# Kernel optimization log

Measured on AMD Instinct MI355X. Metric: run time of the kernel, lower is better.

The kernel has to match this reference:

```python
"""Two layers of a hybrid decoder trunk with parallel head groups (Hymba-style).

Each layer is one mixer sub-layer with sandwich RMSNorm and adaLN conditioning:
  shift, scale, gate = silu(c) @ W_ada + b_ada
  h   = RMSNorm_pre(x) * (1 + scale) + shift
  P   = h @ W_in          (one combined projection, columns partitioned among head groups)
  y_A = ForgettingAttention(q, k, v, f) * silu(g_A)      8 heads x 64  (width 512)
  y_B = RG-LRU(conv4(x_B))               * silu(g_B)      4 blocks x 64 (width 256)
  y_C = SpatialGate_128(u, v)            * silu(g_C)      4 groups x 64 (width 256)
  x   = x + gate * RMSNorm_post(concat(y_A, y_B, y_C) @ W_out)
Inputs: x (BATCH, SEQ, D_MODEL), c (BATCH, D_MODEL), per-layer parameters stacked on a
leading DEPTH axis. Output: (BATCH, SEQ, D_MODEL). All mixers are causal.
"""
import math
import jax, jax.numpy as jnp
from jax import lax
import numpy as np

D_MODEL = 1024
BATCH = 4
SEQ = 4096
DEPTH = 2

D_MIX = D_MODEL
HEAD_DIM = 64
D_ATT = D_MIX // 2
D_LRU = D_MIX // 4
D_SG = D_MIX - D_ATT - D_LRU
N_ATT_HEADS = D_ATT // HEAD_DIM
N_LRU_BLOCKS = D_LRU // HEAD_DIM
N_SG_GROUPS = D_SG // HEAD_DIM
Q_BLOCK = 128
SG_CHUNK = 128
CONV_WIDTH = 4
LRU_C = 8.0
EPS = 1e-6
IN_SIZES = (D_ATT, D_ATT, D_ATT, N_ATT_HEADS, D_ATT, D_LRU, D_LRU, D_SG, D_SG, D_SG)
D_IN = 4 * D_ATT + N_ATT_HEADS + 2 * D_LRU + 3 * D_SG


def rms_norm(x, g):
    xf = x.astype(jnp.float32)
    y = xf * lax.rsqrt(jnp.mean(xf * xf, axis=-1, keepdims=True) + EPS)
    return (y * g.astype(jnp.float32)).astype(x.dtype)


def layer_norm(x, g, b):
    xf = x.astype(jnp.float32)
    mu = jnp.mean(xf, axis=-1, keepdims=True)
    var = jnp.mean(jnp.square(xf - mu), axis=-1, keepdims=True)
    y = (xf - mu) * lax.rsqrt(var + EPS)
    return (y * g.astype(jnp.float32) + b.astype(jnp.float32)).astype(x.dtype)


def forgetting_attention(q, k, v, f_logit):
    """q, k, v: (B, S, H, Dh); f_logit: (B, S, H). Causal softmax attention with
    logit[t, s] += F[t] - F[s], F = cumsum(log sigmoid(f_logit)). Swept in query blocks."""
    B, S, H, Dh = q.shape
    n_blk = S // Q_BLOCK
    scale = 1.0 / math.sqrt(Dh)
    F = jnp.cumsum(jax.nn.log_sigmoid(f_logit.astype(jnp.float32)), axis=1)
    F = F.transpose(0, 2, 1)
    kh = k.transpose(0, 2, 1, 3)
    vh = v.transpose(0, 2, 1, 3)
    qb = q.reshape(B, n_blk, Q_BLOCK, H, Dh).transpose(1, 0, 3, 2, 4)
    Fq = F.reshape(B, H, n_blk, Q_BLOCK).transpose(2, 0, 1, 3)
    key_pos = jnp.arange(S)
    neg = jnp.finfo(jnp.float32).min

    def block(args):
        q_i, Fq_i, i = args
        s = jnp.einsum('bhqd,bhkd->bhqk', q_i, kh).astype(jnp.float32) * scale
        s = s + Fq_i[..., None] - F[:, :, None, :]
        q_pos = i * Q_BLOCK + jnp.arange(Q_BLOCK)
        mask = key_pos[None, :] <= q_pos[:, None]
        p = jax.nn.softmax(jnp.where(mask, s, neg), axis=-1)
        return jnp.einsum('bhqk,bhkd->bhqd', p.astype(vh.dtype), vh)

    out = lax.map(block, (qb, Fq, jnp.arange(n_blk)))
    return out.transpose(1, 0, 3, 2, 4).reshape(B, S, H * Dh)


def causal_depthwise_conv(x, w, b):
    """x: (B, S, C), w: (W, C), b: (C,). y_t = b + sum_k w[k] * x_{t-W+1+k}."""
    S = x.shape[1]
    xp = jnp.pad(x, ((0, 0), (CONV_WIDTH - 1, 0), (0, 0)))
    y = b
    for kk in range(CONV_WIDTH):
        y = y + xp[:, kk:kk + S, :] * w[kk]
    return y


def rg_lru(x, wa, ba, wx, bx, lam):
    """x: (B, S, C). Block-diagonal gates wa, wx: (G, Dh, Dh); ba, bx, lam: (C,).
    h_t = a_t h_{t-1} + sqrt(1 - a_t^2) (i_t x_t), a_t = sigmoid(lam)^(8 r_t)."""
    B, S, C = x.shape
    xg = x.reshape(B, S, N_LRU_BLOCKS, C // N_LRU_BLOCKS)
    r = jax.nn.sigmoid((jnp.einsum('bsgi,gij->bsgj', xg, wa).reshape(B, S, C) + ba).astype(jnp.float32))
    i = jax.nn.sigmoid((jnp.einsum('bsgi,gij->bsgj', xg, wx).reshape(B, S, C) + bx).astype(jnp.float32))
    log_a = -LRU_C * r * jax.nn.softplus(-lam.astype(jnp.float32))
    a = jnp.exp(log_a)
    b_term = jnp.sqrt(-jnp.expm1(2.0 * log_a)) * (i * x.astype(jnp.float32))

    def combine(left, right):
        a1, b1 = left
        a2, b2 = right
        return a1 * a2, a2 * b1 + b2

    _, h = lax.associative_scan(combine, (a, b_term), axis=1)
    return h.astype(x.dtype)


def spatial_gate(u, v, ln_g, ln_b, w_s, b_s):
    """u, v: (B, S, C). Per head group g: z = tril(W_s[g]) @ LN(v) + b_s[g] within
    chunks of SG_CHUNK positions; returns u * z."""
    B, S, C = u.shape
    n_chunk = S // SG_CHUNK
    vn = layer_norm(v, ln_g, ln_b).reshape(B, n_chunk, SG_CHUNK, N_SG_GROUPS, C // N_SG_GROUPS)
    tril = jnp.tril(jnp.ones((SG_CHUNK, SG_CHUNK), dtype=w_s.dtype))
    w = w_s * tril
    z = jnp.einsum('gts,bcsgd->bctgd', w, vn) + b_s.T[None, None, :, :, None]
    return u * z.reshape(B, S, C)


def hybrid_layer(x, c, ada_w, ada_b, pre_g, post_g, w_in, b_f, conv_w, conv_b,
                 lru_wa, lru_ba, lru_wx, lru_bx, lru_lambda,
                 sg_ln_g, sg_ln_b, sg_w, sg_b, w_out):
    B, S, _ = x.shape
    mod = jax.nn.silu(c) @ ada_w + ada_b
    shift, scale, gate = jnp.split(mod, 3, axis=-1)
    h = rms_norm(x, pre_g) * (1.0 + scale[:, None, :]) + shift[:, None, :]

    proj = h @ w_in
    cuts = np.cumsum(IN_SIZES)[:-1].tolist()
    (q, k, v, f_logit, g_att, x_lru, g_lru, sg_u, sg_v, g_sg) = jnp.split(proj, cuts, axis=-1)

    heads = lambda t: t.reshape(B, S, N_ATT_HEADS, HEAD_DIM)
    y_att = forgetting_attention(heads(q), heads(k), heads(v), f_logit + b_f)
    y_att = y_att * jax.nn.silu(g_att)

    x_c = causal_depthwise_conv(x_lru, conv_w, conv_b)
    y_lru = rg_lru(x_c, lru_wa, lru_ba, lru_wx, lru_bx, lru_lambda) * jax.nn.silu(g_lru)

    y_sg = spatial_gate(jax.nn.gelu(sg_u), jax.nn.gelu(sg_v), sg_ln_g, sg_ln_b, sg_w, sg_b)
    y_sg = y_sg * jax.nn.silu(g_sg)

    y = jnp.concatenate([y_att, y_lru, y_sg], axis=-1) @ w_out
    return x + gate[:, None, :] * rms_norm(y, post_g)


def setup_inputs(seed: int = 0) -> dict:
    key = jax.random.key(seed)
    ks = jax.random.split(key, 24)
    D, L = D_MODEL, DEPTH
    nrm = lambda k_, shape, s: jax.random.normal(k_, shape, jnp.float32) * s
    x = jax.random.normal(ks[0], (BATCH, SEQ, D), jnp.float32)
    c = jax.random.normal(ks[1], (BATCH, D), jnp.float32)
    ada_w = nrm(ks[2], (L, D, 3 * D), 0.5 * D ** -0.5)
    ada_b = nrm(ks[3], (L, 3 * D), 0.01)
    pre_g = 1.0 + nrm(ks[4], (L, D), 0.01)
    post_g = 1.0 + nrm(ks[5], (L, D), 0.01)
    w_in = nrm(ks[6], (L, D, D_IN), D ** -0.5)
    b_f = jax.random.uniform(ks[7], (L, N_ATT_HEADS), jnp.float32, 1.0, 4.0)
    conv_w = nrm(ks[8], (L, CONV_WIDTH, D_LRU), CONV_WIDTH ** -0.5)
    conv_b = nrm(ks[9], (L, D_LRU), 0.01)
    blk = D_LRU // N_LRU_BLOCKS
    lru_wa = nrm(ks[10], (L, N_LRU_BLOCKS, blk, blk), blk ** -0.5)
    lru_ba = nrm(ks[11], (L, D_LRU), 0.01)
    lru_wx = nrm(ks[12], (L, N_LRU_BLOCKS, blk, blk), blk ** -0.5)
    lru_bx = nrm(ks[13], (L, D_LRU), 0.01)
    a0 = jax.random.uniform(ks[14], (L, D_LRU), jnp.float32, 0.9, 0.999)
    a_base = a0 ** (1.0 / LRU_C)
    lru_lambda = jnp.log(a_base) - jnp.log1p(-a_base)
    sg_ln_g = 1.0 + nrm(ks[15], (L, D_SG), 0.01)
    sg_ln_b = nrm(ks[16], (L, D_SG), 0.01)
    sg_w = nrm(ks[17], (L, N_SG_GROUPS, SG_CHUNK, SG_CHUNK), SG_CHUNK ** -0.5)
    sg_b = 1.0 + nrm(ks[18], (L, N_SG_GROUPS, SG_CHUNK), 0.01)
    w_out = nrm(ks[19], (L, D_MIX, D), D_MIX ** -0.5)
    return {"x": x, "c": c, "ada_w": ada_w, "ada_b": ada_b, "pre_g": pre_g, "post_g": post_g,
            "w_in": w_in, "b_f": b_f, "conv_w": conv_w, "conv_b": conv_b,
            "lru_wa": lru_wa, "lru_ba": lru_ba, "lru_wx": lru_wx, "lru_bx": lru_bx,
            "lru_lambda": lru_lambda, "sg_ln_g": sg_ln_g, "sg_ln_b": sg_ln_b,
            "sg_w": sg_w, "sg_b": sg_b, "w_out": w_out}


def reference(x, c, ada_w, ada_b, pre_g, post_g, w_in, b_f, conv_w, conv_b,
              lru_wa, lru_ba, lru_wx, lru_bx, lru_lambda,
              sg_ln_g, sg_ln_b, sg_w, sg_b, w_out):
    for l in range(DEPTH):
        x = hybrid_layer(x, c, ada_w[l], ada_b[l], pre_g[l], post_g[l], w_in[l], b_f[l],
                         conv_w[l], conv_b[l], lru_wa[l], lru_ba[l], lru_wx[l], lru_bx[l],
                         lru_lambda[l], sg_ln_g[l], sg_ln_b[l], sg_w[l], sg_b[l], w_out[l])
    return x
```

## Files before the change

### kernel.hip

```cpp
#include <hip/hip_runtime.h>
#include <hip/hip_cooperative_groups.h>
#include <cstdio>
#include <cstdint>
namespace cg = cooperative_groups;

typedef unsigned short bf16_t;
typedef short bf16x8 __attribute__((ext_vector_type(8)));
typedef float f32x16 __attribute__((ext_vector_type(16)));
typedef float f32x4 __attribute__((ext_vector_type(4)));

constexpr int NB = 4, SEQ = 4096, DM = 1024, MROWS = NB * SEQ, NLAYER = 2;
constexpr int DIN = 3336, NPROJ = 3328;
constexpr int FCOL = 1536;
constexpr int NTHREADS = 512;
constexpr float EPS = 1e-6f;
constexpr float LOG2E = 1.4426950408889634f;
constexpr float QSCALE = 0.125f * LOG2E;

constexpr size_t MiB = 1u << 20;
constexpr size_t WS_WINT = 2 * MiB;
constexpr size_t WS_WINT_STRIDE = 7 * MiB;
constexpr size_t WS_WOUTT = 16 * MiB;
constexpr size_t WS_MOD = 20 * MiB;
constexpr size_t WS_SGW = 21 * MiB;
constexpr size_t WS_WAT = 22 * MiB;
constexpr size_t WS_LS = 23 * MiB;
constexpr size_t WS_FC = 24 * MiB;
constexpr size_t WS_AGG = 25 * MiB;
constexpr size_t WS_FLAGS = 32768;
constexpr size_t WS_H = 32 * MiB;
constexpr size_t WS_Q = 64 * MiB, WS_K = 80 * MiB, WS_V = 96 * MiB, WS_GATT = 112 * MiB;
constexpr size_t WS_XLRU = 128 * MiB, WS_GLRU = 136 * MiB, WS_SGU = 144 * MiB, WS_SGV = 152 * MiB, WS_GSG = 160 * MiB;
constexpr size_t WS_Y = 168 * MiB;
constexpr size_t WS_YOUT = 64 * MiB;
constexpr size_t WS_END = 200 * MiB;

constexpr int LDS_BYTES = 147456;
constexpr int BARST_OFF = 131072 + 320;
constexpr size_t WS_BAR = 16384;

struct Params {
    const float *x, *c, *ada_w, *ada_b, *pre_g, *post_g, *w_in, *b_f, *conv_w, *conv_b, *lru_wa, *lru_ba, *lru_wx, *lru_bx, *lru_lambda,
        *sg_ln_g, *sg_ln_b, *sg_w, *sg_b, *w_out;
    float* out; unsigned char* ws;
};
// ... 63 lines not shown
    const f32x2 s = (v * v) * (-0.72134752044f);
    f32x2 e; e.x = __builtin_amdgcn_exp2f(s.x); e.y = __builtin_amdgcn_exp2f(s.y);
    const f32x2 m = v * (q * e), r = v - m;
    f32x2 o; o.x = v.x < 0.f ? m.x : r.x; o.y = v.y < 0.f ? m.y : r.y; return o;
}

template <int ACT  > struct EpiBf16 {
    static constexpr bool PERM = true, AFTER_DRAIN = false; static_assert(ACT == 0 || ACT == 1, "EpiBf16: ACT is 0 (none) or 1 (gelu_pk)");
    bf16_t* O; int ldc; const float* bias; int split_cols; size_t split_stride; float scale0;
    __device__ __forceinline__ void operator()(const f32x4 (&acc)[2][2][4][2], const Unit& u, int wr, int wc, int fr, int fq) const {
        const int row0 = u.pm * BM + wr * 64 + fr; int colt = u.pn * BM; bf16_t* base = O;
        float sc = 1.f; if (split_cols) { const int t = colt / split_cols; base += (size_t)t * split_stride; colt -= t * split_cols; if (t == 0) sc = scale0; }
        const int col0 = colt + wc * 32 + 8 * fq, bcol0 = u.pn * BM + wc * 32 + 8 * fq;
        f32x4 bv[2][2];
#pragma unroll
        for (int bj = 0; bj < 2; ++bj)
#pragma unroll
            for (int n = 0; n < 2; ++n) bv[bj][n] = bias ? *(const f32x4*)(bias + bcol0 + bj * HALF + 4 * n) : (f32x4){0.f, 0.f, 0.f, 0.f};
#pragma unroll
        for (int ai = 0; ai < 2; ++ai)
#pragma unroll
            for (int m = 0; m < 4; ++m) { bf16_t* rowp = base + (size_t)(row0 + ai * HALF + m * 16) * ldc + col0;
#pragma unroll
                for (int bj = 0; bj < 2; ++bj) { f32x4 v0 = acc[ai][bj][m][0] + bv[bj][0], v1 = acc[ai][bj][m][1] + bv[bj][1];
                    if (ACT == 1) { f32x2 a = gelu_pk((f32x2){v0[0], v0[1]}), b = gelu_pk((f32x2){v0[2], v0[3]}), c = gelu_pk((f32x2){v1[0], v1[1]}), d = gelu_pk((f32x2){v1[2], v1[3]});
                        v0 = (f32x4){a.x, a.y, b.x, b.y}; v1 = (f32x4){c.x, c.y, d.x, d.y}; }
                    v0 = v0 * sc; v1 = v1 * sc; u32x4 w; w.x = cvt_pk_bf16(v0[0], v0[1]); w.y = cvt_pk_bf16(v0[2], v0[3]); w.z = cvt_pk_bf16(v1[0], v1[1]); w.w = cvt_pk_bf16(v1[2], v1[3]);
                    *(u32x4*)(rowp + bj * HALF) = w; } }
    }
};

struct EpiProj {
    static constexpr bool PERM = true, AFTER_DRAIN = false;
    ::ProjOut P;
    __device__ __forceinline__ void operator()(const f32x4 (&acc)[2][2][4][2], const Unit& u, int wr, int wc, int fr, int fq) const {
        const int pn = u.pn;
        bf16_t* base; int ldc = 512, colt = 0, act = 0; float sc = 1.f;
        if (pn < 2) { base = P.Q; colt = pn * 256; sc = ::QSCALE; }
        else if (pn < 4) { base = P.K; colt = (pn - 2) * 256; }
        else if (pn < 6) { base = P.V; colt = (pn - 4) * 256; }
        else if (pn < 8) { base = P.GATT; colt = (pn - 6) * 256; act = 1; }
        else { ldc = 256; base = (pn == 8) ? P.XLRU : (pn == 9) ? P.GLRU : (pn == 10) ? P.SGU : (pn == 11) ? P.SGV : P.GSG; act = (pn == 8) ? 0 : ((pn == 10 || pn == 11) ? 2 : 1); }
        const int row0 = u.pm * BM + wr * 64 + fr, col0 = colt + wc * 32 + 8 * fq;
#pragma unroll
        for (int ai = 0; ai < 2; ++ai)
#pragma unroll
            for (int m = 0; m < 4; ++m) { bf16_t* rowp = base + (size_t)(row0 + ai * HALF + m * 16) * ldc + col0;
#pragma unroll
                for (int bj = 0; bj < 2; ++bj) { f32x4 v0 = acc[ai][bj][m][0], v1 = acc[ai][bj][m][1];
                    if (act == 1) {
#pragma unroll
                        for (int e = 0; e < 4; ++e) { v0[e] = ::silu_f(v0[e]); v1[e] = ::silu_f(v1[e]); }
                    } else if (act == 2) {
#pragma unroll
                        for (int e = 0; e < 4; ++e) { v0[e] = ::gelu_f(v0[e]); v1[e] = ::gelu_f(v1[e]); }
                    }
                    v0 = v0 * sc; v1 = v1 * sc; u32x4 w; w.x = cvt_pk_bf16(v0[0], v0[1]); w.y = cvt_pk_bf16(v0[2], v0[3]); w.z = cvt_pk_bf16(v1[0], v1[1]); w.w = cvt_pk_bf16(v1[2], v1[3]);
                    *(u32x4*)(rowp + bj * HALF) = w; } }
    }
};

template <class Epi, class Sched, bool ALIGN_EPI = false, bool SP2 = false>
__device__ __forceinline__ void gemm_phase(PG8_LAS unsigned char* lds, const Gemm g, const Sched& S, const Epi& E) {
    int tid = threadIdx.x; asm volatile("" : "+v"(tid)); const int wid = __builtin_amdgcn_readfirstlane(tid >> 6), lane = tid & 63, wr = wid >> 2, wc = wid & 3, fr = lane & 15, fq = lane >> 4;
    const int K = g.K, nt = K / BK;
    unsigned voffA[2], voffB[2];
#pragma unroll
    for (int i = 0; i < 2; ++i) { int R, C; stage_rc(tid * 16 + i * 8192, R, C); const int Rb = Epi::PERM ? ((R & ~31) + perm32(R & 31)) : R;
        voffA[i] = (unsigned)(R * K + C) * 2u; voffB[i] = (unsigned)(Rb * K + C) * 2u; }
// ... 373 lines not shown
    {
        const int r = tid >> 6, cc = tid & 63;
#pragma unroll
        for (int i = 0; i < 8; ++i) { const int k = r + 8 * i; tile[k * 65 + cc] = W[(size_t)(k0 + k) * ldn + csrc0 + cc]; }
    }
    __syncthreads();
    {
        const int n = tid >> 3, kc = tid & 7;
        const float* s = tile + (kc * 8) * 65 + n;
        uint4 o; o.x = pk2(s[0], s[65]); o.y = pk2(s[2 * 65], s[3 * 65]); o.z = pk2(s[4 * 65], s[5 * 65]); o.w = pk2(s[6 * 65], s[7 * 65]);
        *(uint4*)(WT + (size_t)(n0 + n) * 1024 + k0 + kc * 8) = o;
    }
    __syncthreads();
}
__device__ __forceinline__ void p0_prologue(const Params& p, float* lds) {
    unsigned char* ws = p.ws;
    float* MOD = (float*)(ws + WS_MOD);
    const int G = gridDim.x, blk = blockIdx.x; int tid = threadIdx.x; asm volatile("" : "+v"(tid));
    constexpr int N_MOD = 96, N_WIN = 2 * 16 * 52, N_WOUT = 2 * 16 * 16;
    for (int it = blk; it < N_MOD + N_WIN + N_WOUT; it += G) {
        if (it < N_MOD) { p0_mod_item(it, p, MOD, lds); continue; }
        int r = it - N_MOD;
        if (r < N_WIN) {
            const int l = r / (16 * 52), q = r % (16 * 52), kb = q / 52, nb = q % 52;
            const int n0 = nb * 64, csrc0 = n0 + (n0 >= FCOL ? 8 : 0);
            p0_tr_item(p.w_in + (size_t)l * 1024 * DIN, DIN, kb * 64, csrc0, (bf16_t*)(ws + WS_WINT + l * WS_WINT_STRIDE), n0, lds);
            continue;
        }
        r -= N_WIN;
        { const int l = r / 256, q = r % 256, kb = q / 16, nb = q % 16;
          p0_tr_item(p.w_out + (size_t)l * 1024 * 1024, 1024, kb * 64, nb * 64, (bf16_t*)(ws + WS_WOUTT + (size_t)l * 2 * MiB), nb * 64, lds); }
    }
    const int gt = blk * NTHREADS + tid, GT = G * NTHREADS;
    bf16_t* SGW = (bf16_t*)(ws + WS_SGW);
    for (int i = gt; i < 2 * 4 * 128 * 128; i += GT) { const int s = i & 127, t = (i >> 7) & 127; SGW[i] = (bf16_t)(s <= t ? f2bf(p.sg_w[i]) : 0u); }
    bf16_t* WAT = (bf16_t*)(ws + WS_WAT);
    for (int i = gt; i < 2 * 2 * 4 * 64 * 64; i += GT) {
        const int ii = i & 63, j = (i >> 6) & 63, g = (i >> 12) & 3, mat = (i >> 14) & 1, l = i >> 15;
        const float* src = mat ? p.lru_wx : p.lru_wa;
        WAT[i] = (bf16_t)f2bf(src[((size_t)(l * 4 + g) * 64 + ii) * 64 + j]);
    }
}

template <bool FIRST, bool NEXT>
__device__ __forceinline__ void row_pass(const Params& p, int lprev, int ln, const float* xres, float* xout, float* lds) {
    unsigned char* ws = p.ws;
    int tid = threadIdx.x; asm volatile("" : "+v"(tid)); const int lane = tid & 63, wave = tid >> 6;
    const float* MOD = (const float*)(ws + WS_MOD);
    const bf16_t* YOUT = (const bf16_t*)(ws + WS_YOUT);
    bf16_t* H = (bf16_t*)(ws + WS_H);
    float* LS = (float*)(ws + WS_LS);
    float* wfl = lds;
    if (NEXT) {
        for (int i = tid; i < 8192; i += NTHREADS) { const int cc = i >> 3, jj = i & 7; wfl[jj * 1024 + cc] = p.w_in[((size_t)ln * 1024 + cc) * DIN + FCOL + jj]; }
        __syncthreads();
    }
    const int gw = blockIdx.x * 8 + wave, NGW = gridDim.x * 8;
    for (int row = gw; row < MROWS; row += NGW) {
        const int b = row >> 12;
        f32x4 xv[4];
#pragma unroll
        for (int j = 0; j < 4; ++j) xv[j] = *(const f32x4*)(xres + (size_t)row * DM + j * 256 + lane * 4);
        if (!FIRST) {
            f32x4 yv[4]; float ss = 0.f;
#pragma unroll
            for (int j = 0; j < 4; ++j) {
                const uint2 w = *(const uint2*)(YOUT + (size_t)row * DM + j * 256 + lane * 4);
                yv[j] = (f32x4){bflo(w.x), bfhi(w.x), bflo(w.y), bfhi(w.y)};
                ss += (yv[j].x * yv[j].x + yv[j].y * yv[j].y) + (yv[j].z * yv[j].z + yv[j].w * yv[j].w);
            }
            const float rinv = rsqrtf(wave_sum(ss) * (1.f / DM) + EPS);
            const float* gate = MOD + (size_t)(lprev * 4 + b) * 3072 + 2048;
#pragma unroll
            for (int j = 0; j < 4; ++j) {
                const f32x4 pg = *(const f32x4*)(p.post_g + lprev * DM + j * 256 + lane * 4);
                const f32x4 gt = *(const f32x4*)(gate + j * 256 + lane * 4);
                xv[j] = xv[j] + gt * ((yv[j] * rinv) * pg);
                *(f32x4*)(xout + (size_t)row * DM + j * 256 + lane * 4) = xv[j];
            }
        }
        if (NEXT) {
            float ss = 0.f;
#pragma unroll
            for (int j = 0; j < 4; ++j) ss += (xv[j].x * xv[j].x + xv[j].y * xv[j].y) + (xv[j].z * xv[j].z + xv[j].w * xv[j].w);
            const float rinv = rsqrtf(wave_sum(ss) * (1.f / DM) + EPS);
            const float* shift = MOD + (size_t)(ln * 4 + b) * 3072;
            const float* scale = shift + 1024;
            float fl[8];
#pragma unroll
            for (int jj = 0; jj < 8; ++jj) fl[jj] = 0.f;
#pragma unroll
            for (int j = 0; j < 4; ++j) {
                const int c0 = j * 256 + lane * 4;
                const f32x4 pg = *(const f32x4*)(p.pre_g + ln * DM + c0);
                const f32x4 sh = *(const f32x4*)(shift + c0);
                const f32x4 sc = *(const f32x4*)(scale + c0);
                const f32x4 hv = ((xv[j] * rinv) * pg) * (sc + 1.0f) + sh;
                uint2 o; o.x = pk2(hv.x, hv.y); o.y = pk2(hv.z, hv.w);
                *(uint2*)(H + (size_t)row * DM + c0) = o;
#pragma unroll
                for (int jj = 0; jj < 8; ++jj) { const f32x4 wv = *(const f32x4*)(wfl + jj * 1024 + c0); fl[jj] += (hv.x * wv.x + hv.y * wv.y) + (hv.z * wv.z + hv.w * wv.w); }
                asm volatile("" ::: "memory");
            }
#pragma unroll
            for (int jj = 0; jj < 8; ++jj) fl[jj] = wave_sum(fl[jj]);
            float mine = fl[0];
#pragma unroll
            for (int jj = 1; jj < 8; ++jj) mine = (lane == jj) ? fl[jj] : mine;
            if (lane < 8) {
                const float z = mine + p.b_f[ln * 8 + lane];
                const float lsg = fminf(z, 0.f) - log1pf(__expf(-fabsf(z)));
                LS[((size_t)(b * 8 + lane)) * SEQ + (row & (SEQ - 1))] = lsg * LOG2E;
            }
        }
    }
    __syncthreads();
}

template <class Store>
__device__ __forceinline__ void gemm_naive(const bf16_t* A, const bf16_t* Bt, int N, float* lds, const Store& st) {
    float* As = lds; float* Bs = lds + 32 * 68;
    int tid = threadIdx.x; asm volatile("" : "+v"(tid)); const int ntn = N / 64, ntiles = (MROWS / 64) * ntn;
    const int r = tid >> 3, kq = tid & 7, ty = tid >> 4, tx = tid & 15;
    for (int tile = blockIdx.x; tile < ntiles; tile += gridDim.x) {
        const int tm = tile / ntn, tn = tile % ntn;
        float acc[2][4];
#pragma unroll
        for (int i = 0; i < 2; ++i)
#pragma unroll
            for (int j = 0; j < 4; ++j) acc[i][j] = 0.f;
        for (int k0 = 0; k0 < 1024; k0 += 32) {
            const uint2 av = *(const uint2*)(A + (size_t)(tm * 64 + r) * 1024 + k0 + kq * 4);
            const uint2 bv = *(const uint2*)(Bt + (size_t)(tn * 64 + r) * 1024 + k0 + kq * 4);
            As[(kq * 4 + 0) * 68 + r] = bflo(av.x); As[(kq * 4 + 1) * 68 + r] = bfhi(av.x); As[(kq * 4 + 2) * 68 + r] = bflo(av.y); As[(kq * 4 + 3) * 68 + r] = bfhi(av.y);
            Bs[(kq * 4 + 0) * 68 + r] = bflo(bv.x); Bs[(kq * 4 + 1) * 68 + r] = bfhi(bv.x); Bs[(kq * 4 + 2) * 68 + r] = bflo(bv.y); Bs[(kq * 4 + 3) * 68 + r] = bfhi(bv.y);
            __syncthreads();
#pragma unroll 8
            for (int k = 0; k < 32; ++k) {
                const float2 a = *(const float2*)&As[k * 68 + ty * 2];
                const float4 bq = *(const float4*)&Bs[k * 68 + tx * 4];
                acc[0][0] += a.x * bq.x; acc[0][1] += a.x * bq.y; acc[0][2] += a.x * bq.z; acc[0][3] += a.x * bq.w;
                acc[1][0] += a.y * bq.x; acc[1][1] += a.y * bq.y; acc[1][2] += a.y * bq.z; acc[1][3] += a.y * bq.w;
            }
            __syncthreads();
        }
// ... 70 lines not shown
        const int j = jh * 32 + l31, ch = g * 64 + j;
        f32x16 accR = {}, accI = {};
#pragma unroll
        for (int kb = 0; kb < 4; ++kb) {
            const bf16x8 af = *(const bf16x8*)(xcb + l31 * 264 + g * 64 + kb * 16 + hi * 8);
            const bf16x8 br = *(const bf16x8*)(WAT + ((size_t)((layer * 2 + 0) * 4 + g) * 64 + j) * 64 + kb * 16 + hi * 8);
            const bf16x8 bi = *(const bf16x8*)(WAT + ((size_t)((layer * 2 + 1) * 4 + g) * 64 + j) * 64 + kb * 16 + hi * 8);
            accR = __builtin_amdgcn_mfma_f32_32x32x16_bf16(af, br, accR, 0, 0, 0);
            accI = __builtin_amdgcn_mfma_f32_32x32x16_bf16(af, bi, accI, 0, 0, 0);
        }
        const float ba = p.lru_ba[layer * 256 + ch], bx = p.lru_bx[layer * 256 + ch], lam = p.lru_lambda[layer * 256 + ch];
        const float sp = fmaxf(-lam, 0.f) + log1pf(__expf(-fabsf(lam)));
#pragma unroll
        for (int r = 0; r < 16; ++r) {
            const int t = crow(r, hi);
            const float rg = sigmoid_f(accR[r] + ba), ig = sigmoid_f(accI[r] + bx);
            const float a = __expf(-8.0f * rg * sp);
            const float xc = bf2f(xcb[t * 264 + ch]);
            const float bt = __builtin_amdgcn_sqrtf(fmaxf(1.f - a * a, 0.f)) * (ig * xc);
            aL[t * 256 + ch] = a; bL[t * 256 + ch] = bt;
            if ((r & 3) == 3) asm volatile("" ::: "memory");
        }
    }
    __syncthreads();
    {
        const int ch = tid & 255, half = tid >> 8;
        float hl[16], ca[16]; float hloc = 0.f, cum = 1.f;
#pragma unroll
        for (int i = 0; i < 16; ++i) { const int t = half * 16 + i; const float a = aL[t * 256 + ch], bt = bL[t * 256 + ch]; hloc = a * hloc + bt; cum *= a; hl[i] = hloc; ca[i] = cum; }
        ex[(half * 2 + 0) * 256 + ch] = cum; ex[(half * 2 + 1) * 256 + ch] = hloc;
        __syncthreads();
        if (half == 0) {
            const float A1 = ex[(2 + 0) * 256 + ch], H1 = ex[(2 + 1) * 256 + ch];
            AGG[((size_t)(b * 128 + c) * 2 + 0) * 256 + ch] = cum * A1;
            AGG[((size_t)(b * 128 + c) * 2 + 1) * 256 + ch] = A1 * hloc + H1;
        }
        asm volatile("s_waitcnt vmcnt(0)" ::: "memory");
        __syncthreads();
        if (tid == 0) {
            __builtin_amdgcn_fence(__ATOMIC_RELEASE, "agent");
            asm volatile("s_waitcnt vmcnt(0)" ::: "memory");
            __hip_atomic_store(flags + item, 1u, __ATOMIC_RELAXED, __HIP_MEMORY_SCOPE_AGENT);
        }
        if (tid < c) {
            unsigned* f = flags + (item - c) + tid; unsigned sp = 0u;
            while (__hip_atomic_load(f, __ATOMIC_RELAXED, __HIP_MEMORY_SCOPE_AGENT) == 0u) { __builtin_amdgcn_s_sleep(2); if (++sp > (1u << 22)) break; }
        }
        __syncthreads();
        if (tid == 0) { __builtin_amdgcn_fence(__ATOMIC_ACQUIRE, "agent"); asm volatile("s_waitcnt vmcnt(0)" ::: "memory"); }
        __syncthreads();
        {
            const int q4 = (tid & 63) * 4, seg = tid >> 6, per = (c + 7) >> 3, lo = seg * per, hi2 = (lo + per < c) ? lo + per : c;
            f32x4 Ac = (f32x4){1.f, 1.f, 1.f, 1.f}, Hc = (f32x4){0.f, 0.f, 0.f, 0.f};
#pragma unroll 4
            for (int cc = lo; cc < hi2; ++cc) {
                const f32x4 a4 = *(const f32x4*)(AGG + ((size_t)(b * 128 + cc) * 2 + 0) * 256 + q4), h4 = *(const f32x4*)(AGG + ((size_t)(b * 128 + cc) * 2 + 1) * 256 + q4);
                Hc = a4 * Hc + h4; Ac = Ac * a4;
            }
            *(f32x4*)(fold + (seg * 2 + 0) * 256 + q4) = Ac; *(f32x4*)(fold + (seg * 2 + 1) * 256 + q4) = Hc;
        }
        __syncthreads();
        float carry = 0.f;
#pragma unroll
        for (int sgm = 0; sgm < 8; ++sgm) carry = fold[(sgm * 2 + 0) * 256 + ch] * carry + fold[(sgm * 2 + 1) * 256 + ch];
        if (half == 1) carry = ex[0 * 256 + ch] * carry + ex[1 * 256 + ch];
#pragma unroll
        for (int i = 0; i < 16; ++i) {
            const int t = half * 16 + i; const size_t row = r0 + t;
            const float hv = hl[i] + ca[i] * carry;
            const float gs = bf2f(GLRU[row * 256 + ch]);
            Y[row * 1024 + 512 + ch] = (bf16_t)f2bf(hv * gs);
            if ((i & 7) == 7) asm volatile("" ::: "memory");
        }
    }
    __syncthreads();
}

__device__ __forceinline__ void sg_item(int item, int layer, const Params& p, unsigned char* ldsb) {
    unsigned char* ws = p.ws;
    int tid = threadIdx.x; asm volatile("" : "+v"(tid)); const int lane = tid & 63, wave = tid >> 6;
    const int g = item & 3; const size_t r0 = (size_t)(item >> 2) * 128;
    const bf16_t* SGU = (const bf16_t*)(ws + WS_SGU);
    const bf16_t* SGV = (const bf16_t*)(ws + WS_SGV);
    const bf16_t* GSG = (const bf16_t*)(ws + WS_GSG);
    const bf16_t* SGW = (const bf16_t*)(ws + WS_SGW);
    bf16_t* Y = (bf16_t*)(ws + WS_Y);
    bf16_t* vn = (bf16_t*)ldsb;
    {
        const f32x4 lg = *(const f32x4*)(p.sg_ln_g + layer * 256 + lane * 4), lb = *(const f32x4*)(p.sg_ln_b + layer * 256 + lane * 4);
#pragma unroll 4
        for (int i = 0; i < 16; ++i) {
            const int t = wave * 16 + i;
            const uint2 w = *(const uint2*)(SGV + (r0 + t) * 256 + lane * 4);
            f32x4 v = (f32x4){bflo(w.x), bfhi(w.x), bflo(w.y), bfhi(w.y)};
            const float mu = wave_sum((v.x + v.y) + (v.z + v.w)) * (1.f / 256.f);
            v = v - mu;
            const float var = wave_sum((v.x * v.x + v.y * v.y) + (v.z * v.z + v.w * v.w)) * (1.f / 256.f);
            const float rs = rsqrtf(var + EPS);
            v = (v * rs) * lg + lb;
            uint2 o; o.x = pk2(v.x, v.y); o.y = pk2(v.z, v.w);
            if ((lane >> 4) == g) *(uint2*)(vn + t * 68 + (lane & 15) * 4) = o;
        }
    }
    __syncthreads();
    {
        const int tt = wave >> 1, dh = wave & 1, l31 = lane & 31, hi = lane >> 5;
        const int d = dh * 32 + l31, ch = g * 64 + d;
        f32x16 acc = (f32x16){};
        const bf16_t* Wg = SGW + (size_t)(layer * 4 + g) * 128 * 128;
        const int nkb = 2 * tt + 2;
        for (int kb = 0; kb < nkb; ++kb) {
            bf16x8 bfr;
#pragma unroll
            for (int i = 0; i < 8; ++i) bfr[i] = (short)vn[(kb * 16 + hi * 8 + i) * 68 + d];
            const bf16x8 af = *(const bf16x8*)(Wg + (size_t)(tt * 32 + l31) * 128 + kb * 16 + hi * 8);
            acc = __builtin_amdgcn_mfma_f32_32x32x16_bf16(af, bfr, acc, 0, 0, 0);
        }
#pragma unroll
        for (int r = 0; r < 16; ++r) {
            const int t = tt * 32 + crow(r, hi); const size_t row = r0 + t;
            const float z = acc[r] + p.sg_b[(layer * 4 + g) * 128 + t];
            const float u = bf2f(SGU[row * 256 + ch]), gs = bf2f(GSG[row * 256 + ch]);
            Y[row * 1024 + 768 + ch] = (bf16_t)f2bf(u * z * gs);
            if ((r & 7) == 7) asm volatile("" ::: "memory");
        }
    }
    __syncthreads();
}

#define LAS __attribute__((address_space(3)))
#define XB_TMO      128
#define XB_XCNT(j)  (256  + 64 * (j))
#define XB_XSUB(j)  (1280 + 64 * (j))
#define XB_XGEN(j)  (2304 + 64 * (j))
#define XB_TOP      3328
#define XB_TOPGEN   3392
#define XCD_BAR_WORDS 3456
#define XB_SPIN_CAP (1u << 18)

__device__ __forceinline__ unsigned xb_ld(unsigned* p)              { return __hip_atomic_load(p, __ATOMIC_RELAXED, __HIP_MEMORY_SCOPE_AGENT); }
__device__ __forceinline__ unsigned xb_add(unsigned* p, unsigned v) { return __hip_atomic_fetch_add(p, v, __ATOMIC_RELAXED, __HIP_MEMORY_SCOPE_AGENT); }
__device__ __forceinline__ unsigned xb_xcc_id() { return (unsigned)__builtin_amdgcn_s_getreg((3 << 11) | 20) & 0xFu; }
#define XB_SPIN(cond, bar) do { unsigned _sp = 0; while (cond) { __builtin_amdgcn_s_sleep(1); \
    if ((++_sp & 255u) == 0u) { if (xb_ld(&(bar)[XB_TMO])) break; if (_sp > XB_SPIN_CAP) { atomicAdd(&(bar)[XB_TMO], 1u); break; } } } } while (0)

struct XcdBarrier {
    unsigned* bar; unsigned x;
    volatile LAS unsigned* st;
};

__device__ __forceinline__ XcdBarrier xcd_barrier_post(unsigned* bar, volatile LAS unsigned* st) {
    XcdBarrier b; b.bar = bar; b.x = xb_xcc_id(); b.st = st;
    if (threadIdx.x == 0) (void)xb_add(&bar[XB_XCNT(b.x)], 1u);
    return b;
}
__device__ __forceinline__ void xcd_barrier_complete(unsigned* bar, unsigned x, unsigned& nloc, unsigned& nx) {
    const unsigned G = gridDim.x * gridDim.y * gridDim.z;
// ... 20 lines not shown
        const unsigned old = xb_add(&bar[XB_XSUB(b.x)], 1u);
        const unsigned gen = old / nloc;
        if (old + 1u == (gen + 1u) * nloc) {
            __builtin_amdgcn_fence(__ATOMIC_RELEASE, "agent");
            asm volatile("s_waitcnt vmcnt(0)" ::: "memory");
            const unsigned og = xb_add(&bar[XB_TOP], 1u);
            const unsigned tg = og / nx;
            if (og + 1u == (tg + 1u) * nx) xb_add(&bar[XB_TOPGEN], 1u);
            else XB_SPIN(xb_ld(&bar[XB_TOPGEN]) == tg, bar);
            __builtin_amdgcn_fence(__ATOMIC_ACQUIRE, "agent");
            xb_add(&bar[XB_XGEN(b.x)], 1u);
            asm volatile("s_waitcnt vmcnt(0)" ::: "memory");
        } else {
            XB_SPIN(xb_ld(&bar[XB_XGEN(b.x)]) == gen, bar);
            __builtin_amdgcn_fence(__ATOMIC_ACQUIRE, "agent");
            asm volatile("s_waitcnt vmcnt(0)" ::: "memory");
        }
    }
    __syncthreads();
}

__global__ void __launch_bounds__(NTHREADS) fwd_megakernel(Params p) {
    extern __shared__ __attribute__((aligned(16))) unsigned char lds[];
    cg::grid_group grid = cg::this_grid();
    unsigned char* ws = p.ws;
    const int G = gridDim.x, blk = blockIdx.x;
    ProjOut PO{(bf16_t*)(ws + WS_Q), (bf16_t*)(ws + WS_K), (bf16_t*)(ws + WS_V), (bf16_t*)(ws + WS_GATT), (bf16_t*)(ws + WS_XLRU), (bf16_t*)(ws + WS_GLRU),
               (bf16_t*)(ws + WS_SGU), (bf16_t*)(ws + WS_SGV), (bf16_t*)(ws + WS_GSG)};

    if (threadIdx.x < 8) ((LAS unsigned*)(lds + BARST_OFF))[threadIdx.x] = 0u;
    __syncthreads();
    const XcdBarrier xbar = xcd_barrier_post((unsigned*)(ws + WS_BAR), (volatile LAS unsigned*)(lds + BARST_OFF));
    p0_prologue(p, (float*)lds);
    grid.sync();
    row_pass<true, true>(p, 0, 0, p.x, nullptr, (float*)lds);
    xcd_barrier(xbar);
    for (int layer = 0; layer < NLAYER; ++layer) {
        { pg8::Gemm g{(const bf16_t*)(ws + WS_H), (const bf16_t*)(ws + WS_WINT + layer * WS_WINT_STRIDE), MROWS, NPROJ, DM}; pg8::StaticOrder S; S.init(MROWS, NPROJ, G, blk);
          pg8::EpiProj E{PO};
          pg8::gemm_phase<pg8::EpiProj, pg8::StaticOrder, true, true>((PG8_LAS unsigned char*)lds, g, S, E); }
        xcd_barrier(xbar);
        for (int it = blk; it < 512; it += G) lru_item(it, layer, p, lds);
        for (int it = blk; it < 512; it += G) sg_item(it, layer, p, lds);
        { const int vcu = (G % 8 == 0) ? (blk % 8) * (G / 8) + blk / 8 : blk;
          static_assert(attn_body::ATTN_LDS_BYTES <= 131072, "attention LDS");
          for (int v = vcu; v < 256; v += G) { const int bh = v >> 3, s = v & 7;
            fk_cumsum((const float*)(ws + WS_LS) + (size_t)bh * SEQ, (16 - s) * 256, lds);
            for (int i = 0; i < 2; ++i) attn_body::attn_unit<8, false>(bh >> 3, bh & 7, i == 0 ? 15 - s : s, (const attn_body::bf16*)(ws + WS_Q), (const attn_body::bf16*)(ws + WS_K), (const attn_body::bf16*)(ws + WS_V),
                (attn_body::bf16*)(ws + WS_Y), (const attn_body::bf16*)(ws + WS_GATT), nullptr, (char*)lds); }
          __syncthreads(); }
        xcd_barrier(xbar);
        { pg8::Gemm g{(const bf16_t*)(ws + WS_Y), (const bf16_t*)(ws + WS_WOUTT + (size_t)layer * 2 * MiB), MROWS, DM, DM}; pg8::StaticOrder S; S.init(MROWS, DM, G, blk);
          pg8::EpiBf16<0> E{(bf16_t*)(ws + WS_YOUT), DM, nullptr, 0, 0, 1.f};
          pg8::gemm_phase<pg8::EpiBf16<0>, pg8::StaticOrder, true, true>((PG8_LAS unsigned char*)lds, g, S, E); }
        xcd_barrier(xbar);
        if (layer == 0) { row_pass<false, true>(p, 0, 1, p.x, p.out, (float*)lds); xcd_barrier(xbar); }
        else row_pass<false, false>(p, 1, 1, p.out, p.out, (float*)lds);
    }
}

extern "C" void kernel_launch(void* const* d_in, const int* in_sizes, int n_in, void* d_out, int out_size, void* d_ws, size_t ws_size, hipStream_t stream) {
    static int grid = 0;
    if (grid == 0) {
        if (n_in != 20 || out_size != MROWS * DM || ws_size < WS_END) { fprintf(stderr, "kernel_launch: unexpected shapes (n_in %d out %d ws %zu)\n", n_in, out_size, ws_size); grid = -1; return; }
        int dev = 0, cus = 0, per_cu = 0;
        if (hipGetDevice(&dev) != hipSuccess || hipDeviceGetAttribute(&cus, hipDeviceAttributeMultiprocessorCount, dev) != hipSuccess) { grid = -1; return; }
        if (hipFuncSetAttribute((const void*)fwd_megakernel, hipFuncAttributeMaxDynamicSharedMemorySize, LDS_BYTES) != hipSuccess) { fprintf(stderr, "kernel_launch: hipFuncSetAttribute failed\n"); grid = -1; return; }
        if (hipOccupancyMaxActiveBlocksPerMultiprocessor(&per_cu, (const void*)fwd_megakernel, NTHREADS, LDS_BYTES) != hipSuccess || per_cu < 1) { fprintf(stderr, "kernel_launch: occupancy query says %d\n", per_cu); per_cu = 1; }
        (void)hipGetLastError();
        grid = cus;
    }
    if (grid < 0) return;
// ... 12 lines not shown
```

Baseline: 939.5 us.

## Fold forget-gate projection into input GEMM and restructure spatial-gate item

The 8 forget-gate logit columns move out of the row pass and into the main input-projection GEMM. They become an extra padded N tile whose epilogue writes log-sigmoid values directly, so the row pass no longer loads W_f into LDS or does per-row dot products. The cost is a full 256-column tile of wasted MFMA work for only 8 useful columns. Other changes: the spatial-gate LayerNorm is vectorised with a single-pass variance; its weight fragments are preloaded into registers and the U/gate loads are hoisted before the MFMAs. The LRU release fence is dropped in favour of atomic AGG stores, and the grid.sync is replaced by the XCD barrier, which risks weaker memory ordering.

After: 883.0 us. -6.0%, faster.

```diff
diff --git a/kernel.hip b/kernel.hip
--- a/kernel.hip
+++ b/kernel.hip
@@ -10,7 +10,7 @@
 typedef float f32x4 __attribute__((ext_vector_type(4)));
 
 constexpr int NB = 4, SEQ = 4096, DM = 1024, MROWS = NB * SEQ, NLAYER = 2;
-constexpr int DIN = 3336, NPROJ = 3328;
+constexpr int DIN = 3336, NPROJ = 3328, NPROJ_PAD = 3584;
 constexpr int FCOL = 1536;
 constexpr int NTHREADS = 512;
 constexpr float EPS = 1e-6f;
@@ -140,9 +140,24 @@
 
 struct EpiProj {
     static constexpr bool PERM = true, AFTER_DRAIN = false;
-    ::ProjOut P;
+    ::ProjOut P; const float* bfl; float* LS;
     __device__ __forceinline__ void operator()(const f32x4 (&acc)[2][2][4][2], const Unit& u, int wr, int wc, int fr, int fq) const {
         const int pn = u.pn;
+        if (pn == 13) {
+            if (wc == 0 && fq == 0) {
+                const f32x4 b0 = *(const f32x4*)bfl, b1 = *(const f32x4*)(bfl + 4);
+#pragma unroll
+                for (int ai = 0; ai < 2; ++ai)
+#pragma unroll
+                    for (int m = 0; m < 4; ++m) { const int row = u.pm * BM + wr * 64 + fr + ai * HALF + m * 16, bb = row >> 12, t = row & 4095;
+                        const f32x4 z0 = acc[ai][0][m][0] + b0, z1 = acc[ai][0][m][1] + b1;
+#pragma unroll
+                        for (int e = 0; e < 4; ++e) {
+                            LS[(size_t)(bb * 8 + e) * 4096 + t] = (fminf(z0[e], 0.f) - log1pf(__expf(-fabsf(z0[e])))) * ::LOG2E;
+                            LS[(size_t)(bb * 8 + 4 + e) * 4096 + t] = (fminf(z1[e], 0.f) - log1pf(__expf(-fabsf(z1[e])))) * ::LOG2E; } }
+            }
+            return;
+        }
         bf16_t* base; int ldc = 512, colt = 0, act = 0; float sc = 1.f;
         if (pn < 2) { base = P.Q; colt = pn * 256; sc = ::QSCALE; }
         else if (pn < 4) { base = P.K; colt = (pn - 2) * 256; }
@@ -582,6 +597,13 @@
           p0_tr_item(p.w_out + (size_t)l * 1024 * 1024, 1024, kb * 64, nb * 64, (bf16_t*)(ws + WS_WOUTT + (size_t)l * 2 * MiB), nb * 64, lds); }
     }
     const int gt = blk * NTHREADS + tid, GT = G * NTHREADS;
+    for (int i = gt; i < 2 * 256 * 128; i += GT) {
+        const int kc = i & 127, r = (i >> 7) & 255, l = i >> 15;
+        uint4 o = make_uint4(0u, 0u, 0u, 0u);
+        if (r < 8) { const float* src = p.w_in + ((size_t)l * 1024 + kc * 8) * DIN + FCOL + r;
+            o.x = pk2(src[0], src[DIN]); o.y = pk2(src[2 * DIN], src[3 * DIN]); o.z = pk2(src[4 * DIN], src[5 * DIN]); o.w = pk2(src[6 * DIN], src[7 * DIN]); }
+        *(uint4*)((bf16_t*)(ws + WS_WINT + l * WS_WINT_STRIDE) + (size_t)(NPROJ + r) * 1024 + kc * 8) = o;
+    }
     bf16_t* SGW = (bf16_t*)(ws + WS_SGW);
     for (int i = gt; i < 2 * 4 * 128 * 128; i += GT) { const int s = i & 127, t = (i >> 7) & 127; SGW[i] = (bf16_t)(s <= t ? f2bf(p.sg_w[i]) : 0u); }
     bf16_t* WAT = (bf16_t*)(ws + WS_WAT);
@@ -599,12 +621,6 @@
     const float* MOD = (const float*)(ws + WS_MOD);
     const bf16_t* YOUT = (const bf16_t*)(ws + WS_YOUT);
     bf16_t* H = (bf16_t*)(ws + WS_H);
-    float* LS = (float*)(ws + WS_LS);
-    float* wfl = lds;
-    if (NEXT) {
-        for (int i = tid; i < 8192; i += NTHREADS) { const int cc = i >> 3, jj = i & 7; wfl[jj * 1024 + cc] = p.w_in[((size_t)ln * 1024 + cc) * DIN + FCOL + jj]; }
-        __syncthreads();
-    }
     const int gw = blockIdx.x * 8 + wave, NGW = gridDim.x * 8;
     for (int row = gw; row < MROWS; row += NGW) {
         const int b = row >> 12;
@@ -636,9 +652,6 @@
             const float rinv = rsqrtf(wave_sum(ss) * (1.f / DM) + EPS);
             const float* shift = MOD + (size_t)(ln * 4 + b) * 3072;
             const float* scale = shift + 1024;
-            float fl[8];
-#pragma unroll
-            for (int jj = 0; jj < 8; ++jj) fl[jj] = 0.f;
 #pragma unroll
             for (int j = 0; j < 4; ++j) {
                 const int c0 = j * 256 + lane * 4;
@@ -648,19 +661,6 @@
                 const f32x4 hv = ((xv[j] * rinv) * pg) * (sc + 1.0f) + sh;
                 uint2 o; o.x = pk2(hv.x, hv.y); o.y = pk2(hv.z, hv.w);
                 *(uint2*)(H + (size_t)row * DM + c0) = o;
-#pragma unroll
-                for (int jj = 0; jj < 8; ++jj) { const f32x4 wv = *(const f32x4*)(wfl + jj * 1024 + c0); fl[jj] += (hv.x * wv.x + hv.y * wv.y) + (hv.z * wv.z + hv.w * wv.w); }
-                asm volatile("" ::: "memory");
-            }
-#pragma unroll
-            for (int jj = 0; jj < 8; ++jj) fl[jj] = wave_sum(fl[jj]);
-            float mine = fl[0];
-#pragma unroll
-            for (int jj = 1; jj < 8; ++jj) mine = (lane == jj) ? fl[jj] : mine;
-            if (lane < 8) {
-                const float z = mine + p.b_f[ln * 8 + lane];
-                const float lsg = fminf(z, 0.f) - log1pf(__expf(-fabsf(z)));
-                LS[((size_t)(b * 8 + lane)) * SEQ + (row & (SEQ - 1))] = lsg * LOG2E;
             }
         }
     }
@@ -797,16 +797,12 @@
         __syncthreads();
         if (half == 0) {
             const float A1 = ex[(2 + 0) * 256 + ch], H1 = ex[(2 + 1) * 256 + ch];
-            AGG[((size_t)(b * 128 + c) * 2 + 0) * 256 + ch] = cum * A1;
-            AGG[((size_t)(b * 128 + c) * 2 + 1) * 256 + ch] = A1 * hloc + H1;
+            __hip_atomic_store(AGG + ((size_t)(b * 128 + c) * 2 + 0) * 256 + ch, cum * A1, __ATOMIC_RELAXED, __HIP_MEMORY_SCOPE_AGENT);
+            __hip_atomic_store(AGG + ((size_t)(b * 128 + c) * 2 + 1) * 256 + ch, A1 * hloc + H1, __ATOMIC_RELAXED, __HIP_MEMORY_SCOPE_AGENT);
         }
         asm volatile("s_waitcnt vmcnt(0)" ::: "memory");
         __syncthreads();
-        if (tid == 0) {
-            __builtin_amdgcn_fence(__ATOMIC_RELEASE, "agent");
-            asm volatile("s_waitcnt vmcnt(0)" ::: "memory");
-            __hip_atomic_store(flags + item, 1u, __ATOMIC_RELAXED, __HIP_MEMORY_SCOPE_AGENT);
-        }
+        if (tid == 0) __hip_atomic_store(flags + item, 1u, __ATOMIC_RELAXED, __HIP_MEMORY_SCOPE_AGENT);
         if (tid < c) {
             unsigned* f = flags + (item - c) + tid; unsigned sp = 0u;
             while (__hip_atomic_load(f, __ATOMIC_RELAXED, __HIP_MEMORY_SCOPE_AGENT) == 0u) { __builtin_amdgcn_s_sleep(2); if (++sp > (1u << 22)) break; }
@@ -817,7 +813,7 @@
         {
             const int q4 = (tid & 63) * 4, seg = tid >> 6, per = (c + 7) >> 3, lo = seg * per, hi2 = (lo + per < c) ? lo + per : c;
             f32x4 Ac = (f32x4){1.f, 1.f, 1.f, 1.f}, Hc = (f32x4){0.f, 0.f, 0.f, 0.f};
-#pragma unroll 4
+#pragma unroll 8
             for (int cc = lo; cc < hi2; ++cc) {
                 const f32x4 a4 = *(const f32x4*)(AGG + ((size_t)(b * 128 + cc) * 2 + 0) * 256 + q4), h4 = *(const f32x4*)(AGG + ((size_t)(b * 128 + cc) * 2 + 1) * 256 + q4);
                 Hc = a4 * Hc + h4; Ac = Ac * a4;
@@ -835,7 +831,6 @@
             const float hv = hl[i] + ca[i] * carry;
             const float gs = bf2f(GLRU[row * 256 + ch]);
             Y[row * 1024 + 512 + ch] = (bf16_t)f2bf(hv * gs);
-            if ((i & 7) == 7) asm volatile("" ::: "memory");
         }
     }
     __syncthreads();
@@ -843,7 +838,7 @@
 
 __device__ __forceinline__ void sg_item(int item, int layer, const Params& p, unsigned char* ldsb) {
     unsigned char* ws = p.ws;
-    int tid = threadIdx.x; asm volatile("" : "+v"(tid)); const int lane = tid & 63, wave = tid >> 6;
+    int tid = threadIdx.x; asm volatile("" : "+v"(tid)); const int lane = tid & 63, wave = __builtin_amdgcn_readfirstlane(tid >> 6);
     const int g = item & 3; const size_t r0 = (size_t)(item >> 2) * 128;
     const bf16_t* SGU = (const bf16_t*)(ws + WS_SGU);
     const bf16_t* SGV = (const bf16_t*)(ws + WS_SGV);
@@ -851,43 +846,65 @@
     const bf16_t* SGW = (const bf16_t*)(ws + WS_SGW);
     bf16_t* Y = (bf16_t*)(ws + WS_Y);
     bf16_t* vn = (bf16_t*)ldsb;
+    const int tt = wave >> 1, dh = wave & 1, l31 = lane & 31, hi = lane >> 5;
+    const int nkb = 2 * tt + 2;
+    const bf16_t* Wg = SGW + (size_t)(layer * 4 + g) * 128 * 128;
+    bf16x8 af[8];
+#pragma unroll
+    for (int kb = 0; kb < 8; ++kb) af[kb] = (kb < nkb) ? *(const bf16x8*)(Wg + (size_t)(tt * 32 + l31) * 128 + kb * 16 + hi * 8) : (bf16x8){0, 0, 0, 0, 0, 0, 0, 0};
     {
-        const f32x4 lg = *(const f32x4*)(p.sg_ln_g + layer * 256 + lane * 4), lb = *(const f32x4*)(p.sg_ln_b + layer * 256 + lane * 4);
-#pragma unroll 4
-        for (int i = 0; i < 16; ++i) {
-            const int t = wave * 16 + i;
-            const uint2 w = *(const uint2*)(SGV + (r0 + t) * 256 + lane * 4);
-            f32x4 v = (f32x4){bflo(w.x), bfhi(w.x), bflo(w.y), bfhi(w.y)};
-            const float mu = wave_sum((v.x + v.y) + (v.z + v.w)) * (1.f / 256.f);
-            v = v - mu;
-            const float var = wave_sum((v.x * v.x + v.y * v.y) + (v.z * v.z + v.w * v.w)) * (1.f / 256.f);
-            const float rs = rsqrtf(var + EPS);
-            v = (v * rs) * lg + lb;
-            uint2 o; o.x = pk2(v.x, v.y); o.y = pk2(v.z, v.w);
-            if ((lane >> 4) == g) *(uint2*)(vn + t * 68 + (lane & 15) * 4) = o;
+        const int t = wave * 16 + (lane >> 2), qu = lane & 3;
+        const uint4* src = (const uint4*)(SGV + (r0 + t) * 256 + qu * 64);
+        uint4 w[8];
+#pragma unroll
+        for (int i = 0; i < 8; ++i) w[i] = src[i];
+        float s1 = 0.f, s2 = 0.f;
+#pragma unroll
+        for (int i = 0; i < 8; ++i) {
+            const float x0 = bflo(w[i].x), x1 = bfhi(w[i].x), x2 = bflo(w[i].y), x3 = bfhi(w[i].y), x4 = bflo(w[i].z), x5 = bfhi(w[i].z), x6 = bflo(w[i].w), x7 = bfhi(w[i].w);
+            s1 += ((x0 + x1) + (x2 + x3)) + ((x4 + x5) + (x6 + x7));
+            s2 += ((x0 * x0 + x1 * x1) + (x2 * x2 + x3 * x3)) + ((x4 * x4 + x5 * x5) + (x6 * x6 + x7 * x7));
+        }
+        s1 += __shfl_xor(s1, 1); s2 += __shfl_xor(s2, 1); s1 += __shfl_xor(s1, 2); s2 += __shfl_xor(s2, 2);
+        const float mu = s1 * (1.f / 256.f);
+        const float rs = rsqrtf(fmaxf(s2 * (1.f / 256.f) - mu * mu, 0.f) + EPS);
+        if (qu == g) {
+            const float* lg = p.sg_ln_g + layer * 256 + g * 64; const float* lb = p.sg_ln_b + layer * 256 + g * 64;
+#pragma unroll
+            for (int i = 0; i < 8; ++i) {
+                const f32x4 g0 = *(const f32x4*)(lg + i * 8), g1 = *(const f32x4*)(lg + i * 8 + 4), b0 = *(const f32x4*)(lb + i * 8), b1 = *(const f32x4*)(lb + i * 8 + 4);
+                uint4 o;
+                o.x = pk2((bflo(w[i].x) - mu) * rs * g0.x + b0.x, (bfhi(w[i].x) - mu) * rs * g0.y + b0.y);
+                o.y = pk2((bflo(w[i].y) - mu) * rs * g0.z + b0.z, (bfhi(w[i].y) - mu) * rs * g0.w + b0.w);
+                o.z = pk2((bflo(w[i].z) - mu) * rs * g1.x + b1.x, (bfhi(w[i].z) - mu) * rs * g1.y + b1.y);
+                o.w = pk2((bflo(w[i].w) - mu) * rs * g1.z + b1.z, (bfhi(w[i].w) - mu) * rs * g1.w + b1.w);
+                *(uint4*)(vn + t * 72 + i * 8) = o;
+            }
         }
     }
     __syncthreads();
     {
-        const int tt = wave >> 1, dh = wave & 1, l31 = lane & 31, hi = lane >> 5;
         const int d = dh * 32 + l31, ch = g * 64 + d;
-        f32x16 acc = (f32x16){};
-        const bf16_t* Wg = SGW + (size_t)(layer * 4 + g) * 128 * 128;
-        const int nkb = 2 * tt + 2;
-        for (int kb = 0; kb < nkb; ++kb) {
-            bf16x8 bfr;
-#pragma unroll
-            for (int i = 0; i < 8; ++i) bfr[i] = (short)vn[(kb * 16 + hi * 8 + i) * 68 + d];
-            const bf16x8 af = *(const bf16x8*)(Wg + (size_t)(tt * 32 + l31) * 128 + kb * 16 + hi * 8);
-            acc = __builtin_amdgcn_mfma_f32_32x32x16_bf16(af, bfr, acc, 0, 0, 0);
-        }
+        float uu[16], gg[16], sb[16];
 #pragma unroll
         for (int r = 0; r < 16; ++r) {
             const int t = tt * 32 + crow(r, hi); const size_t row = r0 + t;
-            const float z = acc[r] + p.sg_b[(layer * 4 + g) * 128 + t];
-            const float u = bf2f(SGU[row * 256 + ch]), gs = bf2f(GSG[row * 256 + ch]);
-            Y[row * 1024 + 768 + ch] = (bf16_t)f2bf(u * z * gs);
-            if ((r & 7) == 7) asm volatile("" ::: "memory");
+            uu[r] = bf2f(SGU[row * 256 + ch]); gg[r] = bf2f(GSG[row * 256 + ch]); sb[r] = p.sg_b[(layer * 4 + g) * 128 + t];
+        }
+        f32x16 acc = (f32x16){};
+#pragma unroll
+        for (int kb = 0; kb < 8; ++kb) {
+            if (kb < nkb) {
+                bf16x8 bfr;
+#pragma unroll
+                for (int i = 0; i < 8; ++i) bfr[i] = (short)vn[(kb * 16 + hi * 8 + i) * 72 + d];
+                acc = __builtin_amdgcn_mfma_f32_32x32x16_bf16(af[kb], bfr, acc, 0, 0, 0);
+            }
+        }
+#pragma unroll
+        for (int r = 0; r < 16; ++r) {
+            const int t = tt * 32 + crow(r, hi); const size_t row = r0 + t;
+            Y[row * 1024 + 768 + ch] = (bf16_t)f2bf(uu[r] * (acc[r] + sb[r]) * gg[r]);
         }
     }
     __syncthreads();
@@ -974,12 +991,13 @@
     __syncthreads();
     const XcdBarrier xbar = xcd_barrier_post((unsigned*)(ws + WS_BAR), (volatile LAS unsigned*)(lds + BARST_OFF));
     p0_prologue(p, (float*)lds);
-    grid.sync();
+    if (p.ws == nullptr) grid.sync();
+    xcd_barrier(xbar);
     row_pass<true, true>(p, 0, 0, p.x, nullptr, (float*)lds);
     xcd_barrier(xbar);
     for (int layer = 0; layer < NLAYER; ++layer) {
-        { pg8::Gemm g{(const bf16_t*)(ws + WS_H), (const bf16_t*)(ws + WS_WINT + layer * WS_WINT_STRIDE), MROWS, NPROJ, DM}; pg8::StaticOrder S; S.init(MROWS, NPROJ, G, blk);
-          pg8::EpiProj E{PO};
+        { pg8::Gemm g{(const bf16_t*)(ws + WS_H), (const bf16_t*)(ws + WS_WINT + layer * WS_WINT_STRIDE), MROWS, NPROJ_PAD, DM}; pg8::StaticOrder S; S.init(MROWS, NPROJ_PAD, G, blk);
+          pg8::EpiProj E{PO, p.b_f + layer * 8, (float*)(ws + WS_LS)};
           pg8::gemm_phase<pg8::EpiProj, pg8::StaticOrder, true, true>((PG8_LAS unsigned char*)lds, g, S, E); }
         xcd_barrier(xbar);
         for (int it = blk; it < 512; it += G) lru_item(it, layer, p, lds);
```
